# Optimization experiments

Measured on AMD Instinct MI355X. Metric: run time of the kernel, lower is better.

## Reference

```python
"""Hybrid bidirectional encoder layer.

Each layer has two residual sub-layers:
  1. RMSNorm -> one combined input projection whose columns are partitioned among
     a bidirectional multi-scale retention branch (RetNet, chunkwise form, rotary
     positions, decay gamma^|n-m|) and a bidirectional HGRN2 branch (state-expanded
     gated linear recurrence, chunkwise form, separate forget gates per direction,
     learned per-layer lower bound). Each branch is normalised per head, output
     gated, projected to D_MODEL, and the branches are merged by per-channel sigmoid
     gates computed from the normalised input, followed by one output projection.
  2. RMSNorm -> gated MLP with a centred depthwise convolution (width 3) on the
     activation path (ConvFFN / MixFFN).
A final RMSNorm closes the trunk. The same weights process two request groups.

Inputs:  x_prompt (BATCH, SEQ, D_MODEL), x_sample (DEC_BATCH, DEC_SEQ, D_MODEL)
Outputs: (y_prompt (BATCH, SEQ, D_MODEL), y_sample (DEC_BATCH, DEC_SEQ, D_MODEL))
"""
import jax
import jax.numpy as jnp
from jax import lax
import numpy as np

D_MODEL = 1024
BATCH = 16
SEQ = 2048
DEPTH = 1
DEC_BATCH = 8
DEC_SEQ = 4096

RET_HEADS = 8
RET_DK = 64
RET_DV = 64
RET_WIDTH = RET_HEADS * RET_DV
RET_CHUNK = 128
ROPE_BASE = 10000.0
HG_HEADS = 4
HG_DK = 128
HG_DV = 128
HG_KDIM = HG_HEADS * HG_DK
HG_WIDTH = HG_HEADS * HG_DV
HG_CHUNK = 64
HG_SUB = 8
D_FF = 2816
CONV_W = 3
EPS = 1e-6
IN_SPLITS = (RET_HEADS * RET_DK, RET_HEADS * RET_DK, RET_WIDTH, RET_WIDTH,
             HG_KDIM, HG_KDIM, HG_KDIM, HG_WIDTH, HG_WIDTH, D_MODEL, D_MODEL)
D_IN = 2 * RET_HEADS * RET_DK + 2 * RET_WIDTH + 3 * HG_KDIM + 2 * HG_WIDTH + 2 * D_MODEL
F32 = jnp.float32


def rmsnorm(x, w):
    xf = x.astype(F32)
    y = xf * lax.rsqrt(jnp.mean(xf * xf, axis=-1, keepdims=True) + EPS)
    return (y * w.astype(F32)).astype(x.dtype)


def head_rms(o):
    return o * lax.rsqrt(jnp.mean(o * o, axis=-1, keepdims=True) + EPS)


def split_heads(t, n_heads):
    b, l, _ = t.shape
    return t.reshape(b, l, n_heads, -1).transpose(0, 2, 1, 3).astype(F32)


def merge_heads(t):
    b, h, l, d = t.shape
    return t.transpose(0, 2, 1, 3).reshape(b, l, h * d)


def to_chunks(t, c):
    b, h, l, d = t.shape
    return t.reshape(b, h, l // c, c, d)


def flip_seq(t):
    return jnp.flip(t, axis=2)


def rotary(x):
    l, d = x.shape[-2], x.shape[-1]
    half = d // 2
    inv_freq = ROPE_BASE ** (-jnp.arange(half, dtype=F32) / half)
    ang = jnp.arange(l, dtype=F32)[:, None] * inv_freq[None, :]
    cos, sin = jnp.cos(ang), jnp.sin(ang)
    x1, x2 = x[..., :half], x[..., half:]
    return jnp.concatenate([x1 * cos - x2 * sin, x1 * sin + x2 * cos], axis=-1)


def chunk_state_scan(decay, ds):
    def step(s, inp):
        a, d = inp
        return a * s + d, s
    _, prev = lax.scan(step, jnp.zeros(ds.shape[1:], ds.dtype), (decay, ds))
    return prev


def retention_dir(q, k, v, log_gamma, inclusive):
    C = RET_CHUNK
    qc, kc, vc = to_chunks(q, C), to_chunks(k, C), to_chunks(v, C)
    idx = jnp.arange(C, dtype=F32)
    lg = log_gamma[:, None, None]
    diff = idx[:, None] - idx[None, :]
    mask = (diff >= 0) if inclusive else (diff > 0)
    dmat = jnp.where(mask, jnp.exp(jnp.where(mask, diff, 0.0) * lg), 0.0)
    scores = jnp.einsum('bhnid,bhnjd->bhnij', qc, kc) * dmat[None, :, None]
    o_intra = jnp.einsum('bhnij,bhnje->bhnie', scores, vc)
    k_w = kc * jnp.exp((C - 1.0 - idx)[:, None] * lg)[None, :, None]
    ds = jnp.einsum('bhncd,bhnce->bhnde', k_w, vc)
    ds_n = jnp.moveaxis(ds, 2, 0)
    decay = jnp.broadcast_to(jnp.exp(C * log_gamma)[None, None, :, None, None],
                             (ds_n.shape[0], 1, ds_n.shape[2], 1, 1))
    prev = jnp.moveaxis(chunk_state_scan(decay, ds_n), 0, 2)
    q_w = qc * jnp.exp((idx + 1.0)[:, None] * lg)[None, :, None]
    o_cross = jnp.einsum('bhncd,bhnde->bhnce', q_w, prev)
    return (o_intra + o_cross).reshape(v.shape)


def hgrn2_dir(q, k, v, g):
    C, c = HG_CHUNK, HG_SUB
    ns = C // c
    qc, kc, vc, gc = [to_chunks(t, C) for t in (q, k, v, g)]
    b = jnp.cumsum(gc, axis=-2)
    b_last = b[..., -1:, :]
    ds = jnp.einsum('bhncd,bhnce->bhnde', kc * jnp.exp(b_last - b), vc)
    decay = jnp.swapaxes(jnp.moveaxis(jnp.exp(b_last), 2, 0), -1, -2)
    prev = jnp.moveaxis(chunk_state_scan(decay, jnp.moveaxis(ds, 2, 0)), 0, 2)
    o_cross = jnp.einsum('bhncd,bhnde->bhnce', qc * jnp.exp(b), prev)
    sh = qc.shape[:3] + (ns, c, qc.shape[-1])
    qs, ks, bs = qc.reshape(sh), kc.reshape(sh), b.reshape(sh)
    vs = vc.reshape(qc.shape[:3] + (ns, c, vc.shape[-1]))
    b_start = jnp.concatenate([jnp.zeros_like(bs[..., :1, -1:, :]), bs[..., :-1, -1:, :]],
                              axis=-3)
    q_t = qs * jnp.exp(bs - b_start)
    before = jnp.arange(C)[None, :] < (jnp.arange(ns) * c)[:, None]
    rel = b_start - b[..., None, :, :]
    k_t = kc[..., None, :, :] * jnp.where(before[:, :, None], jnp.exp(jnp.minimum(rel, 0.0)), 0.0)
    a_inter = jnp.einsum('bhnaid,bhnajd->bhnaij', q_t, k_t)
    o_inter = jnp.einsum('bhnaij,bhnje->bhnaie', a_inter, vc)
    tri = jnp.arange(c)[:, None] >= jnp.arange(c)[None, :]
    rel_d = bs[..., :, None, :] - bs[..., None, :, :]
    dec = jnp.where(tri[..., None], jnp.exp(jnp.minimum(rel_d, 0.0)), 0.0)
    a_diag = jnp.einsum('bhnaid,bhnajd,bhnaijd->bhnaij', qs, ks, dec)
    o_diag = jnp.einsum('bhnaij,bhnaje->bhnaie', a_diag, vs)
    o_sub = (o_inter + o_diag).reshape(vc.shape)
    return (o_cross + o_sub).reshape(v.shape)


def token_mixer(hn, w_in, lb, w_ret_norm, w_hg_norm, w_ret_up, w_hg_up, w_out):
    dt = hn.dtype
    proj = hn @ w_in
    offsets = np.cumsum(IN_SPLITS)[:-1].tolist()
    rq, rk, rv, rg, hq, hf_fwd, hf_bwd, hi, hg, ga, gb = jnp.split(proj, offsets, axis=-1)

    q = rotary(split_heads(rq, RET_HEADS))
    k = rotary(split_heads(rk, RET_HEADS)) * RET_DK ** -0.5
    v = split_heads(rv, RET_HEADS)
    log_gamma = jnp.log(1.0 - 2.0 ** (-5.0 - jnp.arange(RET_HEADS, dtype=F32)))
    o_ret = (retention_dir(q, k, v, log_gamma, True)
             + flip_seq(retention_dir(flip_seq(q), flip_seq(k), flip_seq(v), log_gamma, False)))
    ret = merge_heads(head_rms(o_ret)) * w_ret_norm.astype(F32) * jax.nn.silu(rg.astype(F32))

    q2 = jax.nn.silu(split_heads(hq, HG_HEADS))
    i2 = split_heads(hi, HG_HEADS)

    def forget(pre, lower):
        f = lower + (1.0 - lower) * jax.nn.sigmoid(pre.astype(F32))
        return split_heads(1.0 - f, HG_HEADS), split_heads(jnp.log(f), HG_HEADS)

    k_f, g_f = forget(hf_fwd, lb[0])
    k_b, g_b = forget(hf_bwd, lb[1])
    o_hg = (hgrn2_dir(q2, k_f, i2, g_f)
            + flip_seq(hgrn2_dir(flip_seq(q2), flip_seq(k_b), flip_seq(i2), flip_seq(g_b))))
    hgo = merge_heads(head_rms(o_hg)) * w_hg_norm.astype(F32) * jax.nn.silu(hg.astype(F32))

    merged = (jax.nn.sigmoid(ga.astype(F32)) * (ret.astype(dt) @ w_ret_up).astype(F32)
              + jax.nn.sigmoid(gb.astype(F32)) * (hgo.astype(dt) @ w_hg_up).astype(F32))
    return merged.astype(dt) @ w_out


def conv_ffn(hn, w_ffn_in, conv_w, conv_b, w_ffn_down):
    dt = hn.dtype
    u, v = jnp.split(hn @ w_ffn_in, 2, axis=-1)
    pad = CONV_W // 2
    up = jnp.pad(u, ((0, 0), (pad, pad), (0, 0)))
    L = u.shape[1]
    uc = conv_b
    for t in range(CONV_W):
        uc = uc + up[:, t:t + L] * conv_w[t]
    return (jax.nn.gelu(uc) * v).astype(dt) @ w_ffn_down


def encode(x, w_in, lower_bounds, w_ret_norm, w_hg_norm, w_ret_up, w_hg_up, w_out,
           norm_mix, norm_ffn, w_ffn_in, conv_w, conv_b, w_ffn_down, norm_final):
    lbs = jnp.cumsum(jax.nn.softmax(lower_bounds.astype(F32), axis=0), axis=0)
    h = x
    for l in range(DEPTH):
        h = h + token_mixer(rmsnorm(h, norm_mix[l]), w_in[l], lbs[l], w_ret_norm[l],
                            w_hg_norm[l], w_ret_up[l], w_hg_up[l], w_out[l])
        h = h + conv_ffn(rmsnorm(h, norm_ffn[l]), w_ffn_in[l], conv_w[l], conv_b[l],
                         w_ffn_down[l])
    return rmsnorm(h, norm_final)


def setup_inputs(seed: int = 0) -> dict:
    key = jax.random.key(seed)
    ks = jax.random.split(key, 16)

    def dense(k, shape, fan_in):
        return jax.random.normal(k, shape, F32) * fan_in ** -0.5

    def gain(k, shape):
        return 1.0 + 0.02 * jax.random.normal(k, shape, F32)

    return {
        "x_prompt": jax.random.normal(ks[0], (BATCH, SEQ, D_MODEL), F32),
        "x_sample": jax.random.normal(ks[1], (DEC_BATCH, DEC_SEQ, D_MODEL), F32),
        "w_in": dense(ks[2], (DEPTH, D_MODEL, D_IN), D_MODEL),
        "lower_bounds": 0.1 * jax.random.normal(ks[3], (DEPTH + 1, 2, HG_KDIM), F32),
        "w_ret_norm": gain(ks[4], (DEPTH, RET_WIDTH)),
        "w_hg_norm": gain(ks[5], (DEPTH, HG_WIDTH)),
        "w_ret_up": dense(ks[6], (DEPTH, RET_WIDTH, D_MODEL), RET_WIDTH),
        "w_hg_up": dense(ks[7], (DEPTH, HG_WIDTH, D_MODEL), HG_WIDTH),
        "w_out": dense(ks[8], (DEPTH, D_MODEL, D_MODEL), D_MODEL),
        "norm_mix": gain(ks[9], (DEPTH, D_MODEL)),
        "norm_ffn": gain(ks[10], (DEPTH, D_MODEL)),
        "w_ffn_in": dense(ks[11], (DEPTH, D_MODEL, 2 * D_FF), D_MODEL),
        "conv_w": dense(ks[12], (DEPTH, CONV_W, D_FF), CONV_W),
        "conv_b": 0.01 * jax.random.normal(ks[13], (DEPTH, D_FF), F32),
        "w_ffn_down": dense(ks[14], (DEPTH, D_FF, D_MODEL), D_FF),
        "norm_final": gain(ks[15], (D_MODEL,)),
    }


def reference(x_prompt, x_sample, w_in, lower_bounds, w_ret_norm, w_hg_norm, w_ret_up,
              w_hg_up, w_out, norm_mix, norm_ffn, w_ffn_in, conv_w, conv_b, w_ffn_down,
              norm_final):
    y_prompt = encode(x_prompt, w_in, lower_bounds, w_ret_norm, w_hg_norm, w_ret_up, w_hg_up,
                      w_out, norm_mix, norm_ffn, w_ffn_in, conv_w, conv_b, w_ffn_down,
                      norm_final)
    y_sample = encode(x_sample, w_in, lower_bounds, w_ret_norm, w_hg_norm, w_ret_up, w_hg_up,
                      w_out, norm_mix, norm_ffn, w_ffn_in, conv_w, conv_b, w_ffn_down,
                      norm_final)
    return (y_prompt, y_sample)
```

## Files before the change

kernel.hip:

```cpp
#include <hip/hip_runtime.h>
#include <hip/hip_cooperative_groups.h>
#include <cstdio>
#include <cstdint>
namespace cg = cooperative_groups;

#ifndef MK_COOP
#define MK_COOP 1
#endif

#define LAS __attribute__((address_space(3)))
#define DI __device__ __forceinline__
typedef unsigned short bf16_t;
typedef short bf16x8 __attribute__((ext_vector_type(8)));
typedef float f32x4 __attribute__((ext_vector_type(4)));
typedef unsigned u32x4 __attribute__((ext_vector_type(4)));
typedef unsigned u32x2 __attribute__((ext_vector_type(2)));

constexpr int D = 1024, DIN = 6656, DFF = 2816, NFF2 = 5632;
constexpr int MH = 32768;
constexpr float EPS = 1e-6f;
constexpr int NTHREADS = 512;
constexpr int C_RQ = 0, C_RK = 512, C_RV = 1024, C_RG = 1536, C_HQ = 2048, C_HFF = 2560, C_HFB = 3072, C_HI = 3584, C_HG = 4096, C_GA = 4608, C_GB = 5632;

__device__ __forceinline__ float lg2gamma(int h) {
    float r = -0.04580368961312479f;
    r = h == 1 ? -0.02272007650008353f : r; r = h == 2 ? -0.011315313227834146f : r; r = h == 3 ? -0.005646563141142063f : r;
    r = h == 4 ? -0.0028205190623786626f : r; r = h == 5 ? -0.0014095702546713536f : r; r = h == 6 ? -0.0007046129765893727f : r; r = h == 7 ? -0.0003522634716290214f : r;
    return r;
}

constexpr size_t MiB = 1u << 20;
constexpr size_t WS_OML = 0;
constexpr size_t WS_ROT = 1 * MiB;
constexpr size_t WS_WIN = 2 * MiB;
constexpr size_t WS_WR = 15 * MiB;
constexpr size_t WS_WH = 16 * MiB;
constexpr size_t WS_WO = 17 * MiB;
constexpr size_t WS_WF = 19 * MiB;
constexpr size_t WS_WD = 30 * MiB;
constexpr size_t WS_HN = 36 * MiB;
constexpr size_t WS_SS1 = 164 * MiB;
constexpr size_t WS_SS2 = 168 * MiB;
constexpr size_t WS_HE = 168 * MiB;
constexpr size_t WS_RSRAW = 170 * MiB;
constexpr size_t WS_RST = 202 * MiB;
constexpr size_t WS_HST = 234 * MiB;
constexpr size_t WS_PJ = 362 * MiB;
constexpr size_t WS_GT = 650 * MiB;
constexpr size_t WS_G = 426 * MiB;
constexpr size_t WS_RET = 778 * MiB;
constexpr size_t WS_MG = 170 * MiB;
constexpr size_t WS_A2 = 298 * MiB;
constexpr size_t WS_SIDE = 970 * MiB;
constexpr size_t WS_END = 990 * MiB;

constexpr size_t WS_CNT = 131072;
constexpr size_t WS_BAR = 65536;
constexpr size_t PJ_HG0 = (size_t)2048 * MH, PJ_G0 = (size_t)4608 * MH;
__host__ __device__ __forceinline__ size_t pj_ret(int stream, int hd) { return ((size_t)(stream * 8 + hd) * MH) * 64; }
__host__ __device__ __forceinline__ size_t pj_hg(int stream, int hd) { return PJ_HG0 + ((size_t)(stream * 4 + hd) * MH) * 128; }
constexpr int LDS_BYTES = 147456;
constexpr int LDS_BARW = 147456 - 64;

DI float bf2f(unsigned short b) { return __uint_as_float((unsigned)b << 16); }
DI float bflo(unsigned u) { return __uint_as_float(u << 16); }
DI float bfhi(unsigned u) { return __uint_as_float(u & 0xffff0000u); }
typedef __bf16 bf16v2_t __attribute__((ext_vector_type(2)));
DI unsigned pk2(float lo, float hi) { bf16v2_t v; v[0] = (__bf16)lo; v[1] = (__bf16)hi; return __builtin_bit_cast(unsigned, v); }
DI unsigned short f2bf(float f) { return (unsigned short)(pk2(f, 0.f) & 0xffffu); }
DI float sigm(float x) { return __builtin_amdgcn_rcpf(1.f + __builtin_amdgcn_exp2f(-1.4426950408889634f * x)); }
DI f32x4 sig4_exp2(f32x4 t) {
    f32x4 d;
#pragma unroll
    for (int j = 0; j < 4; ++j) d[j] = 1.f + __builtin_amdgcn_exp2f(fminf(t[j], 28.853900817779268f));
    const float p01 = d[0] * d[1], p23 = d[2] * d[3];
    const float rr = __builtin_amdgcn_rcpf(p01 * p23);
    const float r01 = rr * p23, r23 = rr * p01;
    return (f32x4){r01 * d[1], r01 * d[0], r23 * d[3], r23 * d[2]};
}
DI int opaque(int x) { asm volatile("" : "+v"(x)); return x; }
DI float wave_sum(float v) {
#pragma unroll
    for (int o = 1; o < 64; o <<= 1) v += __shfl_xor(v, o);
    return v;
}
// ... 127 lines not shown
        cur = nxt; cA = nA; cB = nB; ++ui;
        if constexpr (ALIGN_EPI) { if (wr == 1) PG8_BAR; }
    }
    PG8_WAIT_V(0);
    if constexpr (!ALIGN_EPI) { if (wr == 0) PG8_BAR; }
    PG8_BAR;
#undef PG8_SA
#undef PG8_SB
#undef PG8_STAGE
#undef PG8_LDA
#undef PG8_LDB
#undef PG8_MMA
#undef PG8_WAIT_V
#undef PG8_WAIT_L
#undef PG8_BAR
#undef PG8_SCHED
}
}
using pg8::Unit;

typedef f32x4 AccT[2][2][4][2];

struct EpiProj {
    static constexpr bool PERM = true, MIDK = false;
    bf16_t* O; const float* rot; const float* oml; int Lmask;
    DI void operator()(const AccT& acc, const Unit& u, int wr, int wc, int fr, int fq) const {
        const int pn = u.pn;
        const int row0 = u.pm * 256 + wr * 64 + fr;
        size_t base[2]; int rp;
#pragma unroll
        for (int bj = 0; bj < 2; ++bj) {
            if (pn < 8) { rp = 64; base[bj] = pj_ret(pn >> 1, (pn & 1) * 4 + bj * 2 + (wc >> 1)) + (wc & 1) * 32 + 8 * fq; }
            else if (pn < 18) { rp = 128; base[bj] = pj_hg((pn - 8) >> 1, (pn & 1) * 2 + bj) + wc * 32 + 8 * fq; }
            else { rp = 2048; base[bj] = PJ_G0 + (size_t)(Lmask >> 11) * MH * 2048 + (size_t)((pn - 18) * 256 + bj * 128 + wc * 32 + 8 * fq); }
        }
        int mode;
        if (pn < 4) mode = 4; else if (pn < 6) mode = 0; else if (pn < 10) mode = 1; else if (pn < 14) mode = 3; else if (pn < 16) mode = 0; else if (pn < 18) mode = 1; else mode = 2;
        if (mode == 4) {
            const float sc = pn < 2 ? 1.f : 0.125f;
            const int fi = 16 * (wc & 1) + 4 * fq;
#pragma unroll
            for (int ai = 0; ai < 2; ++ai)
#pragma unroll
                for (int m = 0; m < 4; ++m) {
                    const int row = row0 + ai * 128 + m * 16; const int pos = row & Lmask;
                    const f32x4 cs = *(const f32x4*)(rot + pos * 32 + fi) * sc, sn = *(const f32x4*)(rot + 4096 * 32 + pos * 32 + fi) * sc;
#pragma unroll
                    for (int bj = 0; bj < 2; ++bj) {
                        const f32x4 x1 = acc[ai][bj][m][0], x2 = acc[ai][bj][m][1];
                        const f32x4 o1 = x1 * cs - x2 * sn, o2 = x1 * sn + x2 * cs;
                        *(u32x4*)(O + base[bj] + (size_t)row * rp) = pack8(o1, o2);
                    }
                }
        } else if (mode == 0) {
#pragma unroll
            for (int ai = 0; ai < 2; ++ai)
#pragma unroll
                for (int m = 0; m < 4; ++m) {
                    const size_t row = (size_t)(row0 + ai * 128 + m * 16);
#pragma unroll
                    for (int bj = 0; bj < 2; ++bj) *(u32x4*)(O + base[bj] + row * rp) = pack8(acc[ai][bj][m][0], acc[ai][bj][m][1]);
                }
        } else if (mode == 2) {
#pragma unroll
            for (int ai = 0; ai < 2; ++ai)
#pragma unroll
                for (int m = 0; m < 4; ++m) {
// ... 23 lines not shown
                    const size_t row = (size_t)(row0 + ai * 128 + m * 16);
#pragma unroll
                    for (int bj = 0; bj < 2; ++bj) {
                        f32x4 y[2];
#pragma unroll
                        for (int n = 0; n < 2; ++n) {
                            const f32x4 x = acc[ai][bj][m][n];
                            const f32x4 sg = sig4_exp2(x * sgn);
                            y[n] = ((mode == 1) ? x : om[bj][n]) * sg;
                        }
                        *(u32x4*)(O + base[bj] + row * rp) = pack8(y[0], y[1]);
                    }
                }
        }
    }
};

struct EpiRes {
    static constexpr bool PERM = true, MIDK = false;
    const float* base0; const float* base1; float* out; bf16_t* a2; float* ss;
    DI void operator()(const AccT& acc, const Unit& u, int wr, int wc, int fr, int fq) const {
        const int row0 = u.pm * 256 + wr * 64 + fr, col0 = u.pn * 256 + wc * 32 + 8 * fq;
        const float* base = u.pm < MH / 256 ? base0 : base1 - (size_t)MH * D;
#pragma unroll
        for (int ai = 0; ai < 2; ++ai)
#pragma unroll
            for (int m = 0; m < 4; ++m) {
                const size_t row = (size_t)(row0 + ai * 128 + m * 16);
                float s = 0.f;
#pragma unroll
                for (int bj = 0; bj < 2; ++bj) {
                    const float* bp = base + row * D + col0 + bj * 128;
                    const f32x4 h0 = *(const f32x4*)bp + acc[ai][bj][m][0], h1 = *(const f32x4*)(bp + 4) + acc[ai][bj][m][1];
                    float* op = out + row * D + col0 + bj * 128;
                    *(f32x4*)op = h0; *(f32x4*)(op + 4) = h1;
                    if (a2) *(u32x4*)(a2 + row * D + col0 + bj * 128) = pack8(h0, h1);
                    s += (h0[0] * h0[0] + h0[1] * h0[1]) + (h0[2] * h0[2] + h0[3] * h0[3]) + (h1[0] * h1[0] + h1[1] * h1[1]) + (h1[2] * h1[2] + h1[3] * h1[3]);
                }
                s += __shfl_xor(s, 16); s += __shfl_xor(s, 32);
                if (fq == 0) ss[row * 16 + u.pn * 4 + wc] = s;
            }
    }
};

template <int CTRL> DI float dpp_mov(float x) { return __builtin_bit_cast(float, __builtin_amdgcn_update_dpp(0, __builtin_bit_cast(int, x), CTRL, 0xf, 0xf, false)); }
template <int CTRL> DI f32x4 dpp4(const f32x4 x) { return (f32x4){dpp_mov<CTRL>(x[0]), dpp_mov<CTRL>(x[1]), dpp_mov<CTRL>(x[2]), dpp_mov<CTRL>(x[3])}; }
template <int CTRL> DI float dpp_movo(float old, float x) { return __builtin_bit_cast(float, __builtin_amdgcn_update_dpp(__builtin_bit_cast(int, old), __builtin_bit_cast(int, x), CTRL, 0xf, 0xf, false)); }
template <int CTRL> DI f32x4 dpp4o(const f32x4 o, const f32x4 x) { return (f32x4){dpp_movo<CTRL>(o[0], x[0]), dpp_movo<CTRL>(o[1], x[1]), dpp_movo<CTRL>(o[2], x[2]), dpp_movo<CTRL>(o[3], x[3])}; }
DI float gelu_tanh(float x) { const float z = 1.5957691216057308f * (x + 0.044715f * x * x * x); return x * sigm(z); }
DI f32x4 gelu_tanh4(f32x4 x) { const f32x4 t = (x + (x * x * x) * 0.044715f) * (-1.5957691216057308f * 1.4426950408889634f); return x * sig4_exp2(t); }
struct EpiFfn {
    static constexpr bool PERM = true, MIDK = false;
    const float* ss; const float* cw; const float* cb; bf16_t* G; float* SIDE; LAS float* HAL;
    DI void operator()(AccT& acc, const Unit& u, int wr, int wc, int fr, int fq) const {
        const int row0 = u.pm * 256 + wr * 64 + fr, c0 = wc * 32 + 8 * fq, f0 = u.pn * 128 + c0;
        LAS float* RSL = HAL + 1024;
        { const int t = opaque(threadIdx.x);
          if (t < 256) { const f32x4* sp = (const f32x4*)(ss + (size_t)(u.pm * 256 + t) * 16); const f32x4 s4 = (sp[0] + sp[1]) + (sp[2] + sp[3]);
                         RSL[t] = rsqrtf(((s4[0] + s4[1]) + (s4[2] + s4[3])) * (1.f / D) + EPS); } }
        asm volatile("s_waitcnt lgkmcnt(0)" ::: "memory"); __builtin_amdgcn_s_barrier(); asm volatile("" ::: "memory");
#pragma unroll
        for (int ai = 0; ai < 2; ++ai)
#pragma unroll
            for (int m = 0; m < 4; ++m) {
                const float rs = RSL[ai * 128 + wr * 64 + m * 16 + fr];
#pragma unroll
                for (int bj = 0; bj < 2; ++bj)
#pragma unroll
                    for (int n = 0; n < 2; ++n) acc[ai][bj][m][n] = acc[ai][bj][m][n] * rs;
// ... 41 lines not shown
                if (m == 3 && b == 3 && fr == 15) {
                    float* sd = SIDE + ((size_t)(u.pm * 2 + 1) * 3) * DFF + f0;
#pragma unroll
                    for (int n = 0; n < 2; ++n) { *(f32x4*)(sd + 4 * n) = x[n]; *(f32x4*)(sd + DFF + 4 * n) = acc[ai][0][m][n]; *(f32x4*)(sd + 2 * DFF + 4 * n) = acc[ai][1][m][n]; }
                }
            }
        }
    }
};
DI void ffn_fixup_phase(const float* __restrict__ SIDE, const float* __restrict__ cw, bf16_t* __restrict__ G, int gtid, int NT) {
    constexpr int NCH = DFF / 8;
    for (int idx = gtid; idx < (2 * MH / 256) * 2 * NCH; idx += NT) {
        const int ci = idx % NCH, pw = idx / NCH, which = pw & 1, pm = pw >> 1, f0 = 8 * ci;
        const int row = 256 * pm + (which ? 255 : 0), L = row < MH ? 2048 : 4096, pos = row & (L - 1);
        const float* sd = SIDE + ((size_t)(pm * 2 + which) * 3) * DFF + f0;
        const bool has = which ? (pos != L - 1) : (pos != 0);
        const float* nb = SIDE + ((size_t)((which ? pm + 1 : pm - 1) * 2 + (which ? 0 : 1)) * 3 + 1) * DFF + f0;
        const float* wg = cw + (which ? 2 * DFF : 0) + f0;
        f32x4 y[2];
#pragma unroll
        for (int n = 0; n < 2; ++n) {
            f32x4 x = *(const f32x4*)(sd + 4 * n); const f32x4 vv = *(const f32x4*)(sd + 2 * DFF + 4 * n);
            if (has) x = x + *(const f32x4*)(wg + 4 * n) * *(const f32x4*)(nb + 4 * n);
#pragma unroll
            for (int j = 0; j < 4; ++j) y[n][j] = gelu_tanh(x[j]) * vv[j];
        }
        *(u32x4*)(G + (size_t)row * DFF + f0) = pack8(y[0], y[1]);
    }
}


struct EpiFinal {
    static constexpr bool PERM = true, MIDK = false;
    const float* base; float* out; const float* wfin; float* xs; unsigned* cnt; LAS unsigned char* lx;
    DI void operator()(AccT& acc, const Unit& u, int wr, int wc, int fr, int fq) const {
        LAS float* PT = (LAS float*)lx; LAS float* ST = (LAS float*)(lx + 4096); volatile LAS unsigned* FL = (volatile LAS unsigned*)(lx + 4096 + 1024);
        const int row0 = u.pm * 256 + wr * 64 + fr, col0 = u.pn * 256 + wc * 32 + 8 * fq;
        const int tid = opaque(threadIdx.x), lane = tid & 63, wid = __builtin_amdgcn_readfirstlane(tid >> 6);
#pragma unroll
        for (int ai = 0; ai < 2; ++ai)
#pragma unroll
            for (int m = 0; m < 4; ++m) {
                const size_t row = (size_t)(row0 + ai * 128 + m * 16);
                float s = 0.f;
#pragma unroll
                for (int bj = 0; bj < 2; ++bj) {
                    const float* bp = base + row * D + col0 + bj * 128;
                    const f32x4 h0 = *(const f32x4*)bp + acc[ai][bj][m][0], h1 = *(const f32x4*)(bp + 4) + acc[ai][bj][m][1];
                    acc[ai][bj][m][0] = h0; acc[ai][bj][m][1] = h1;
                    s += (h0[0] * h0[0] + h0[1] * h0[1]) + (h0[2] * h0[2] + h0[3] * h0[3]) + (h1[0] * h1[0] + h1[1] * h1[1]) + (h1[2] * h1[2] + h1[3] * h1[3]);
                }
                s += __shfl_xor(s, 16); s += __shfl_xor(s, 32);
                if (fq == 0) PT[(ai * 128 + wr * 64 + m * 16 + fr) * 4 + wc] = s;
            }
        asm volatile("s_waitcnt lgkmcnt(0)" ::: "memory"); __builtin_amdgcn_s_barrier(); asm volatile("" ::: "memory");
        const int prow = wid * 32 + (lane & 31);
        if (lane < 32) {
            const float tot = (PT[prow * 4 + 0] + PT[prow * 4 + 1]) + (PT[prow * 4 + 2] + PT[prow * 4 + 3]);
            __hip_atomic_store(xs + ((size_t)(u.pm * 256 + prow) * 4 + u.pn), tot, __ATOMIC_RELAXED, __HIP_MEMORY_SCOPE_AGENT);
        }
        asm volatile("s_waitcnt vmcnt(0)" ::: "memory");
        if (lane == 0) __hip_atomic_fetch_add(cnt + 64 * u.pm, 1u, __ATOMIC_RELAXED, __HIP_MEMORY_SCOPE_AGENT);
        if (wid == 0) {
            unsigned spins = 0;
            for (;;) {
                if ((unsigned)__builtin_amdgcn_readfirstlane(__hip_atomic_load(cnt + 64 * u.pm, __ATOMIC_RELAXED, __HIP_MEMORY_SCOPE_AGENT)) >= 32u) break;
                if (++spins > (1u << 22)) break;
                __builtin_amdgcn_s_sleep(2);
            }
            __builtin_amdgcn_fence(__ATOMIC_ACQUIRE, "agent");
            if (lane == 0) FL[0] = 1u;
        }
        asm volatile("s_waitcnt vmcnt(0) lgkmcnt(0)" ::: "memory"); __builtin_amdgcn_s_barrier(); asm volatile("" ::: "memory");
        if (lane < 32) {
            const float* sl = xs + (size_t)(u.pm * 256 + prow) * 4;
            const float t0 = __hip_atomic_load(sl + 0, __ATOMIC_RELAXED, __HIP_MEMORY_SCOPE_AGENT), t1 = __hip_atomic_load(sl + 1, __ATOMIC_RELAXED, __HIP_MEMORY_SCOPE_AGENT);
            const float t2 = __hip_atomic_load(sl + 2, __ATOMIC_RELAXED, __HIP_MEMORY_SCOPE_AGENT), t3 = __hip_atomic_load(sl + 3, __ATOMIC_RELAXED, __HIP_MEMORY_SCOPE_AGENT);
            ST[prow] = rsqrtf(((t0 + t1) + (t2 + t3)) * (1.f / D) + EPS);
        }
        asm volatile("s_waitcnt vmcnt(0) lgkmcnt(0)" ::: "memory"); __builtin_amdgcn_s_barrier(); asm volatile("" ::: "memory");
        f32x4 wv[2][2];
#pragma unroll
        for (int bj = 0; bj < 2; ++bj)
#pragma unroll
            for (int n = 0; n < 2; ++n) wv[bj][n] = *(const f32x4*)(wfin + col0 + bj * 128 + 4 * n);
#pragma unroll
        for (int ai = 0; ai < 2; ++ai)
#pragma unroll
            for (int m = 0; m < 4; ++m) {
                const int rl = ai * 128 + wr * 64 + m * 16 + fr; const float rs = ST[rl];
                float* op = out + (size_t)(u.pm * 256 + rl) * D + col0;
#pragma unroll
                for (int bj = 0; bj < 2; ++bj) { *(f32x4*)(op + bj * 128) = acc[ai][bj][m][0] * rs * wv[bj][0]; *(f32x4*)(op + bj * 128 + 4) = acc[ai][bj][m][1] * rs * wv[bj][1]; }
            }
    }
};


struct EpiMerge2 {
    static constexpr bool PERM = true, MIDK = true;
    const bf16_t* GT; bf16_t* MG;
    DI void mid(AccT& acc, const Unit& u, int wr, int wc, int fr, int fq) const {
        fr = opaque(fr); fq = opaque(fq);
        const int row0 = u.pm * 256 + wr * 64 + fr, col0 = u.pn * 256 + wc * 32 + 8 * fq;
#pragma unroll
        for (int ai = 0; ai < 2; ++ai)
#pragma unroll
            for (int m = 0; m < 4; ++m) {
                const size_t row = (size_t)(row0 + ai * 128 + m * 16);
#pragma unroll
                for (int bj = 0; bj < 2; ++bj) {
                    f32x4 a0, a1, b0, b1;
                    unpack8(*(const u32x4*)(GT + row * 2048 + col0 + bj * 128), a0, a1);
                    unpack8(*(const u32x4*)(GT + row * 2048 + 1024 + col0 + bj * 128), b0, b1);
#pragma unroll
                    for (int j = 0; j < 4; ++j) { a0[j] *= __builtin_amdgcn_rcpf(fmaxf(b0[j], 1e-30f)); a1[j] *= __builtin_amdgcn_rcpf(fmaxf(b1[j], 1e-30f)); }
                    acc[ai][bj][m][0] = acc[ai][bj][m][0] * a0; acc[ai][bj][m][1] = acc[ai][bj][m][1] * a1;
                }
                asm volatile("" ::: "memory");
            }
    }
    DI void operator()(const AccT& acc, const Unit& u, int wr, int wc, int fr, int fq) const {
        const int row0 = u.pm * 256 + wr * 64 + fr, col0 = u.pn * 256 + wc * 32 + 8 * fq;
#pragma unroll
        for (int ai = 0; ai < 2; ++ai)
#pragma unroll
            for (int m = 0; m < 4; ++m) {
                const size_t row = (size_t)(row0 + ai * 128 + m * 16);
#pragma unroll
                for (int bj = 0; bj < 2; ++bj) {
                    f32x4 b0, b1; unpack8(*(const u32x4*)(GT + row * 2048 + 1024 + col0 + bj * 128), b0, b1);
#pragma unroll
                    for (int j = 0; j < 4; ++j) { b0[j] = fmaxf(b0[j], 1e-30f); b1[j] = fmaxf(b1[j], 1e-30f); }
                    *(u32x4*)(MG + row * D + col0 + bj * 128) = pack8(acc[ai][bj][m][0] * b0, acc[ai][bj][m][1] * b1);
                }
            }
    }
};

template <int MAP> DI int src_col(int p) {
    if (MAP == 1) { if (p < 1024) { const int w = p & 63; const int d = 32 * ((w >> 2) & 1) + 16 * (w >> 5) + 4 * ((w >> 3) & 3) + (w & 3); return (p & ~63) + d; } return p; }
    if (MAP == 2) { const int j = p >> 8, hf = (p >> 7) & 1, c = p & 127; return hf * DFF + 128 * j + c; }
    return p;
}
template <int MAP> DI void p0_item(const float* __restrict__ W, int K, int Nsrc, bf16_t* __restrict__ WT, const float* __restrict__ ks, LAS float* scr, int item, int nblk, int lane, int ldw = 0, int koff = 0) {
    if (ldw == 0) ldw = K;
    const int kb = item / nblk, nb = item % nblk, k0 = 64 * kb, n0 = 32 * nb;
    const int sc = src_col<MAP>(n0 + (lane & 31));
#pragma unroll 8
    for (int i = 0; i < 32; ++i) { const int kk = 2 * i + (lane >> 5); float v = W[(size_t)(k0 + kk) * Nsrc + sc]; if (ks) v *= ks[k0 + kk]; scr[kk * 33 + (lane & 31)] = v; }
    asm volatile("s_waitcnt lgkmcnt(0)" ::: "memory");
    const int c = lane & 7;
#pragma unroll
    for (int j = 0; j < 4; ++j) { const int n = (lane >> 3) + 8 * j; const LAS float* s = scr + (8 * c) * 33 + n;
        u32x4 o; o.x = pk2(s[0 * 33], s[1 * 33]); o.y = pk2(s[2 * 33], s[3 * 33]); o.z = pk2(s[4 * 33], s[5 * 33]); o.w = pk2(s[6 * 33], s[7 * 33]);
        *(u32x4*)(WT + (size_t)(n0 + n) * ldw + koff + k0 + 8 * c) = o; }
    asm volatile("s_waitcnt lgkmcnt(0)" ::: "memory");
}
DI void rms_row_bf16(const float* __restrict__ xrow, const float* __restrict__ w, bf16_t* __restrict__ orow, int lane) {
    const f32x4* xr = (const f32x4*)xrow + lane; f32x4 v[4]; float s = 0.f;
#pragma unroll
    for (int j = 0; j < 4; ++j) { v[j] = xr[64 * j]; s += (v[j][0] * v[j][0] + v[j][1] * v[j][1]) + (v[j][2] * v[j][2] + v[j][3] * v[j][3]); }
    const float rs = rsqrtf(wave_sum(s) * (1.f / D) + EPS);
    u32x2* o8 = (u32x2*)orow + lane;
// ... 373 lines not shown
        if ((++sp & 255u) == 0u) { if (xb_ld(&bar[XB_TMO])) break; if (sp > XB_SPIN_CAP) { atomicAdd(&bar[XB_TMO], 1u); break; } }
    }
    nloc = mine > 0u ? mine : 1u; nx = cnt > 0u ? cnt : 1u;
}
__device__ __forceinline__ void xcd_barrier(const XcdBarrier& b) {
    asm volatile("s_waitcnt vmcnt(0)" ::: "memory");
    __syncthreads();
    if (threadIdx.x == 0) {
        unsigned* bar = b.bar;
        __builtin_amdgcn_s_waitcnt(0);
        unsigned nloc = b.st[0], nx = b.st[1];
        if (nloc == 0u) { xcd_barrier_complete(bar, b.x, nloc, nx); b.st[0] = nloc; b.st[1] = nx; }
        const unsigned old = xb_add(&bar[XB_XSUB(b.x)], 1u);
        const unsigned gen = old / nloc;
        if (old + 1u == (gen + 1u) * nloc) {
            __builtin_amdgcn_fence(__ATOMIC_RELEASE, "agent");
            asm volatile("s_waitcnt vmcnt(0)" ::: "memory");
            const unsigned og = xb_add(&bar[XB_TOP], 1u);
            const unsigned tg = og / nx;
            if (og + 1u == (tg + 1u) * nx) xb_add(&bar[XB_TOPGEN], 1u);
            else XB_SPIN(xb_ld(&bar[XB_TOPGEN]) == tg, bar);
            __builtin_amdgcn_fence(__ATOMIC_ACQUIRE, "agent");
            xb_add(&bar[XB_XGEN(b.x)], 1u);
            asm volatile("s_waitcnt vmcnt(0)" ::: "memory");
        } else {
            XB_SPIN(xb_ld(&bar[XB_XGEN(b.x)]) == gen, bar);
            __builtin_amdgcn_fence(__ATOMIC_ACQUIRE, "agent");
            asm volatile("s_waitcnt vmcnt(0)" ::: "memory");
        }
    }
    __syncthreads();
}
struct Args { const float* in[16]; float* out; unsigned char* ws; int lo, hi; };
constexpr int NPHASE = 14;

template <bool COOP>
__global__ void __launch_bounds__(NTHREADS) fwd(Args a) {
    extern __shared__ __attribute__((aligned(16))) unsigned char lds_raw[];
    LAS unsigned char* lds = (LAS unsigned char*)lds_raw;
    const int G = gridDim.x, bid = blockIdx.x;
    const int NT = G * NTHREADS, NGW = G * 8;
    unsigned char* ws = a.ws;
    float* OML = (float*)(ws + WS_OML); float* ROT = (float*)(ws + WS_ROT);
    bf16_t* WIN = (bf16_t*)(ws + WS_WIN); bf16_t* WR = (bf16_t*)(ws + WS_WR); bf16_t* WH = (bf16_t*)(ws + WS_WH); bf16_t* WO = (bf16_t*)(ws + WS_WO);
    bf16_t* WF = (bf16_t*)(ws + WS_WF); bf16_t* WD = (bf16_t*)(ws + WS_WD); bf16_t* HN = (bf16_t*)(ws + WS_HN);
    float* SS1 = (float*)(ws + WS_SS1); float* SS2 = (float*)(ws + WS_SS2); float* HE = (float*)(ws + WS_HE);
    bf16_t* RSRAW = (bf16_t*)(ws + WS_RSRAW); bf16_t* RST = (bf16_t*)(ws + WS_RST); bf16_t* HST = (bf16_t*)(ws + WS_HST);
    bf16_t* PJ = (bf16_t*)(ws + WS_PJ); bf16_t* GB = (bf16_t*)(ws + WS_G);
    bf16_t* RET = (bf16_t*)(ws + WS_RET); bf16_t* MG = (bf16_t*)(ws + WS_MG); bf16_t* A2 = (bf16_t*)(ws + WS_A2); float* SIDE = (float*)(ws + WS_SIDE);
    const int lo = a.lo, hi = a.hi;
    XcdBarrier xbar; xbar.bar = (unsigned*)(ws + WS_BAR); xbar.x = 0; xbar.st = nullptr;
    if (COOP) {
        volatile LAS unsigned* stw = (volatile LAS unsigned*)(lds + LDS_BARW);
        if (threadIdx.x < 2) stw[threadIdx.x] = 0u;
        __syncthreads();
        xbar = xcd_barrier_post((unsigned*)(ws + WS_BAR), stw);
    }
    int seq = 0;
#ifndef MK_MASK
#define MK_MASK 0xfff
#endif
#define PH_BEGIN(k) if (((MK_MASK >> (k)) & 1) && lo <= seq && seq < hi) { \
    const int tid = opaque(threadIdx.x), lane = tid & 63, wid = __builtin_amdgcn_readfirstlane(tid >> 6); \
    const int gtid = bid * NTHREADS + tid, gw = bid * 8 + wid; (void)lane; (void)gtid; (void)gw;
#define PH_END   if (COOP && seq + 1 < hi) { if (lo < 0) cg::this_grid().sync(); else xcd_barrier(xbar); } } ++seq;

    PH_BEGIN(0)
// ... 25 lines not shown
#pragma unroll
            for (int j = 0; j < 4; ++j) { s0 += (v0[j][0] * v0[j][0] + v0[j][1] * v0[j][1]) + (v0[j][2] * v0[j][2] + v0[j][3] * v0[j][3]); s1 += (v1[j][0] * v1[j][0] + v1[j][1] * v1[j][1]) + (v1[j][2] * v1[j][2] + v1[j][3] * v1[j][3]); }
            const float r0 = rsqrtf(wave_sum(s0) * (1.f / D) + EPS), r1 = rsqrtf(wave_sum(s1) * (1.f / D) + EPS);
            u32x2* o0 = (u32x2*)(HN + (size_t)m * D) + lane; u32x2* o1 = (u32x2*)(HN + (size_t)(MH + m) * D) + lane;
#pragma unroll
            for (int j = 0; j < 4; ++j) { const f32x4 wv = ((const f32x4*)a.in[9])[lane + 64 * j]; const f32x4 y0 = v0[j] * r0 * wv, y1 = v1[j] * r1 * wv;
                u32x2 p0; p0.x = pk2(y0[0], y0[1]); p0.y = pk2(y0[2], y0[3]); o0[64 * j] = p0; u32x2 p1; p1.x = pk2(y1[0], y1[1]); p1.y = pk2(y1[2], y1[3]); o1[64 * j] = p1; }
        }
    PH_END

    for (int g = 0; g < 2; ++g) {
        const int L = g ? 4096 : 2048, nseq = g ? 8 : 16;
        const float* xin = a.in[g]; float* outh = a.out + (size_t)g * MH * D;
        bf16_t* DSRAW = (bf16_t*)outh;
        PH_BEGIN(1)
            pg8::Gemm gm{HN + (size_t)g * MH * D, WIN, MH, DIN, D}; pg8::StaticOrder S; S.init(MH, DIN, G, bid);
            EpiProj E{PJ, ROT, OML, L - 1};
            pg8::gemm_phase<EpiProj, pg8::StaticOrder, true, true>(lds, gm, S, E);
        PH_END
        PH_BEGIN(2)
            if (wid >= 4) __builtin_amdgcn_s_setprio(1);
            { u32x4 R[6]; hgs_fetch(R, PJ, bid, tid);
              for (int it = bid; it < 2048; it += G) hg_state_item(lds, PJ, DSRAW, HE, it, it + G < 2048 ? it + G : -1, R, tid, lane, wid); }
            { u32x4 R[4]; rts_fetch(R, PJ, bid, tid);
              for (int it = bid; it < 2048; it += G) ret_state_item(lds, PJ, RSRAW, it, it + G < 2048 ? it + G : -1, R, tid, lane, wid); }
            __builtin_amdgcn_s_setprio(0);
        PH_END
        PH_BEGIN(3)
            scan_phase(DSRAW, HE, HST, RSRAW, RST, nseq, L, gtid, NT);
        PH_END
        PH_BEGIN(4)
            if (wid >= 4) __builtin_amdgcn_s_setprio(1);
            { u32x4 R[8]; hgo_fetch(R, PJ, bid, tid);
              for (int it = bid; it < 2048; it += G) hg_out_item(lds, PJ, HST, a.in[5], (bf16_t*)a.out + (size_t)g * MH * D, it, it + G < 2048 ? it + G : -1, R, tid, lane, wid); }
            { u32x4 R[6]; rto_fetch(R, PJ, bid, tid);
              for (int it = bid; it < 2048; it += G) ret_out_item(lds, PJ, RST, a.in[4], (bf16_t*)a.out + (size_t)g * MH * D, it, it + G < 2048 ? it + G : -1, R, tid, lane, wid); }
            __builtin_amdgcn_s_setprio(0);
        PH_END
        if (g == 1) {
        PH_BEGIN(5)
            pg8::Gemm gm{(const bf16_t*)a.out, WR, 2 * MH, D, D}; pg8::StaticOrder S; S.init(2 * MH, D, G, bid);
            EpiMerge2 E{PJ + PJ_G0, MG};
            pg8::gemm_phase<EpiMerge2, pg8::StaticOrder, true, true>(lds, gm, S, E);
        PH_END
        }
    }
    {
        const int g = 0; (void)g;
        PH_BEGIN(7)
            pg8::Gemm gm{MG, WO, 2 * MH, D, D}; pg8::StaticOrder S; S.init(2 * MH, D, G, bid);
            EpiRes E{a.in[0], a.in[1], a.out, A2, SS1};
            pg8::gemm_phase<EpiRes, pg8::StaticOrder, true, true>(lds, gm, S, E);
        PH_END
        PH_BEGIN(8)
            pg8::Gemm gm{A2, WF, 2 * MH, NFF2, D}; pg8::StaticOrder S; S.init(2 * MH, NFF2, G, bid);
            EpiFfn E{SS1, a.in[12], a.in[13], GB, SIDE, (LAS float*)(lds + 131072)};
            pg8::gemm_phase<EpiFfn, pg8::StaticOrder, true, true>(lds, gm, S, E);
        PH_END
        PH_BEGIN(9)
            ffn_fixup_phase(SIDE, a.in[12], GB, gtid, NT);
        PH_END
        PH_BEGIN(10)
            pg8::Gemm gm{GB, WD, 2 * MH, D, DFF}; pg8::StaticOrder S; S.init(2 * MH, D, G, bid);
            EpiFinal E{a.out, a.out, a.in[15], SS2, (unsigned*)(ws + WS_CNT), lds + 131072 + 4096};
            pg8::gemm_phase<EpiFinal, pg8::StaticOrder, true, true>(lds, gm, S, E);
        PH_END
    }
#undef PH_BEGIN
#undef PH_END
}

extern "C" void kernel_launch(void* const* d_in, const int* in_sizes, int n_in, void* d_out, int out_size, void* d_ws, size_t ws_size, hipStream_t stream) {
    static int grid = 0;
    if (grid == 0) {
        if (n_in != 16 || ws_size < WS_END) { fprintf(stderr, "kernel_launch: unexpected inputs (n_in %d, ws %zu)\n", n_in, ws_size); grid = -1; return; }
        int dev = 0, cus = 0, per_cu = 0;
        hipGetDevice(&dev); hipDeviceGetAttribute(&cus, hipDeviceAttributeMultiprocessorCount, dev);
#if MK_COOP
        hipFuncSetAttribute((const void*)fwd<true>, hipFuncAttributeMaxDynamicSharedMemorySize, LDS_BYTES);
#endif
#if !MK_COOP
        hipFuncSetAttribute((const void*)fwd<false>, hipFuncAttributeMaxDynamicSharedMemorySize, LDS_BYTES);
#endif
        hipOccupancyMaxActiveBlocksPerMultiprocessor(&per_cu, (const void*)fwd<(MK_COOP != 0)>, NTHREADS, LDS_BYTES);
        if (per_cu < 1) { fprintf(stderr, "kernel_launch: occupancy query says %d blocks per CU\n", per_cu); per_cu = 1; }
        (void)hipGetLastError();
        grid = cus * 1;
    }
    if (grid < 0) return;
    Args a{};
    for (int i = 0; i < 16; ++i) a.in[i] = (const float*)d_in[i];
    a.out = (float*)d_out; a.ws = (unsigned char*)d_ws;
#if MK_COOP
    (void)hipMemsetAsync((char*)d_ws + WS_BAR, 0, 131072, stream);
    a.lo = 0; a.hi = NPHASE;
    void* args[] = {&a};
    hipError_t e = hipLaunchCooperativeKernel((const void*)fwd<true>, dim3(grid), dim3(NTHREADS), args, LDS_BYTES, stream);
// ... 6 lines not shown
```

Measured before the change: 3.209 ms.

## Run merge GEMM per group and drop fp32 residual round-trip through output

The merge GEMM now runs once per request group on a dedicated RET buffer, instead of once over both groups with the retention and HGRN outputs staged in the final output buffer. The gate projection is written to a single shared PJ slot rather than a per-group slot. The residual epilogue now writes only the bf16 copy of the residual stream, and the final GEMM epilogue reads that bf16 residual instead of an fp32 copy. This cuts fp32 write and read traffic and workspace use, at the cost of an extra phase and grid barrier, smaller merge GEMMs, and residual precision reduced to bf16.

```diff
diff --git a/kernel.hip b/kernel.hip
--- a/kernel.hip
+++ b/kernel.hip
@@ -46,11 +46,10 @@
 constexpr size_t WS_RST = 202 * MiB;
 constexpr size_t WS_HST = 234 * MiB;
 constexpr size_t WS_PJ = 362 * MiB;
-constexpr size_t WS_GT = 650 * MiB;
-constexpr size_t WS_G = 426 * MiB;
+constexpr size_t WS_G = 362 * MiB;
 constexpr size_t WS_RET = 778 * MiB;
-constexpr size_t WS_MG = 170 * MiB;
-constexpr size_t WS_A2 = 298 * MiB;
+constexpr size_t WS_MG = 842 * MiB;
+constexpr size_t WS_A2 = 170 * MiB;
 constexpr size_t WS_SIDE = 970 * MiB;
 constexpr size_t WS_END = 990 * MiB;
 
@@ -244,7 +243,7 @@
         for (int bj = 0; bj < 2; ++bj) {
             if (pn < 8) { rp = 64; base[bj] = pj_ret(pn >> 1, (pn & 1) * 4 + bj * 2 + (wc >> 1)) + (wc & 1) * 32 + 8 * fq; }
             else if (pn < 18) { rp = 128; base[bj] = pj_hg((pn - 8) >> 1, (pn & 1) * 2 + bj) + wc * 32 + 8 * fq; }
-            else { rp = 2048; base[bj] = PJ_G0 + (size_t)(Lmask >> 11) * MH * 2048 + (size_t)((pn - 18) * 256 + bj * 128 + wc * 32 + 8 * fq); }
+            else { rp = 2048; base[bj] = PJ_G0 + (pn - 18) * 256 + bj * 128 + wc * 32 + 8 * fq; }
         }
         int mode;
         if (pn < 4) mode = 4; else if (pn < 6) mode = 0; else if (pn < 10) mode = 1; else if (pn < 14) mode = 3; else if (pn < 16) mode = 0; else if (pn < 18) mode = 1; else mode = 2;
@@ -334,9 +333,7 @@
                 for (int bj = 0; bj < 2; ++bj) {
                     const float* bp = base + row * D + col0 + bj * 128;
                     const f32x4 h0 = *(const f32x4*)bp + acc[ai][bj][m][0], h1 = *(const f32x4*)(bp + 4) + acc[ai][bj][m][1];
-                    float* op = out + row * D + col0 + bj * 128;
-                    *(f32x4*)op = h0; *(f32x4*)(op + 4) = h1;
-                    if (a2) *(u32x4*)(a2 + row * D + col0 + bj * 128) = pack8(h0, h1);
+                    *(u32x4*)(a2 + row * D + col0 + bj * 128) = pack8(h0, h1);
                     s += (h0[0] * h0[0] + h0[1] * h0[1]) + (h0[2] * h0[2] + h0[3] * h0[3]) + (h1[0] * h1[0] + h1[1] * h1[1]) + (h1[2] * h1[2] + h1[3] * h1[3]);
                 }
                 s += __shfl_xor(s, 16); s += __shfl_xor(s, 32);
@@ -444,7 +441,7 @@
 
 struct EpiFinal {
     static constexpr bool PERM = true, MIDK = false;
-    const float* base; float* out; const float* wfin; float* xs; unsigned* cnt; LAS unsigned char* lx;
+    const bf16_t* base; float* out; const float* wfin; float* xs; unsigned* cnt; LAS unsigned char* lx;
     DI void operator()(AccT& acc, const Unit& u, int wr, int wc, int fr, int fq) const {
         LAS float* PT = (LAS float*)lx; LAS float* ST = (LAS float*)(lx + 4096); volatile LAS unsigned* FL = (volatile LAS unsigned*)(lx + 4096 + 1024);
         const int row0 = u.pm * 256 + wr * 64 + fr, col0 = u.pn * 256 + wc * 32 + 8 * fq;
@@ -457,8 +454,8 @@
                 float s = 0.f;
 #pragma unroll
                 for (int bj = 0; bj < 2; ++bj) {
-                    const float* bp = base + row * D + col0 + bj * 128;
-                    const f32x4 h0 = *(const f32x4*)bp + acc[ai][bj][m][0], h1 = *(const f32x4*)(bp + 4) + acc[ai][bj][m][1];
+                    f32x4 r0, r1; unpack8(*(const u32x4*)(base + row * D + col0 + bj * 128), r0, r1);
+                    const f32x4 h0 = r0 + acc[ai][bj][m][0], h1 = r1 + acc[ai][bj][m][1];
                     acc[ai][bj][m][0] = h0; acc[ai][bj][m][1] = h1;
                     s += (h0[0] * h0[0] + h0[1] * h0[1]) + (h0[2] * h0[2] + h0[3] * h0[3]) + (h1[0] * h1[0] + h1[1] * h1[1]) + (h1[2] * h1[2] + h1[3] * h1[3]);
                 }
@@ -511,7 +508,7 @@
 
 struct EpiMerge2 {
     static constexpr bool PERM = true, MIDK = true;
-    const bf16_t* GT; bf16_t* MG;
+    const bf16_t* PJ; bf16_t* MG;
     DI void mid(AccT& acc, const Unit& u, int wr, int wc, int fr, int fq) const {
         fr = opaque(fr); fq = opaque(fq);
         const int row0 = u.pm * 256 + wr * 64 + fr, col0 = u.pn * 256 + wc * 32 + 8 * fq;
@@ -523,8 +520,8 @@
 #pragma unroll
                 for (int bj = 0; bj < 2; ++bj) {
                     f32x4 a0, a1, b0, b1;
-                    unpack8(*(const u32x4*)(GT + row * 2048 + col0 + bj * 128), a0, a1);
-                    unpack8(*(const u32x4*)(GT + row * 2048 + 1024 + col0 + bj * 128), b0, b1);
+                    unpack8(*(const u32x4*)(PJ + PJ_G0 + row * 2048 + col0 + bj * 128), a0, a1);
+                    unpack8(*(const u32x4*)(PJ + PJ_G0 + row * 2048 + 1024 + col0 + bj * 128), b0, b1);
 #pragma unroll
                     for (int j = 0; j < 4; ++j) { a0[j] *= __builtin_amdgcn_rcpf(fmaxf(b0[j], 1e-30f)); a1[j] *= __builtin_amdgcn_rcpf(fmaxf(b1[j], 1e-30f)); }
                     acc[ai][bj][m][0] = acc[ai][bj][m][0] * a0; acc[ai][bj][m][1] = acc[ai][bj][m][1] * a1;
@@ -541,7 +538,7 @@
                 const size_t row = (size_t)(row0 + ai * 128 + m * 16);
 #pragma unroll
                 for (int bj = 0; bj < 2; ++bj) {
-                    f32x4 b0, b1; unpack8(*(const u32x4*)(GT + row * 2048 + 1024 + col0 + bj * 128), b0, b1);
+                    f32x4 b0, b1; unpack8(*(const u32x4*)(PJ + PJ_G0 + row * 2048 + 1024 + col0 + bj * 128), b0, b1);
 #pragma unroll
                     for (int j = 0; j < 4; ++j) { b0[j] = fmaxf(b0[j], 1e-30f); b1[j] = fmaxf(b1[j], 1e-30f); }
                     *(u32x4*)(MG + row * D + col0 + bj * 128) = pack8(acc[ai][bj][m][0] * b0, acc[ai][bj][m][1] * b1);
@@ -981,7 +978,7 @@
     __syncthreads();
 }
 struct Args { const float* in[16]; float* out; unsigned char* ws; int lo, hi; };
-constexpr int NPHASE = 14;
+constexpr int NPHASE = 15;
 
 template <bool COOP>
 __global__ void __launch_bounds__(NTHREADS) fwd(Args a) {
@@ -1073,18 +1070,16 @@
         PH_BEGIN(4)
             if (wid >= 4) __builtin_amdgcn_s_setprio(1);
             { u32x4 R[8]; hgo_fetch(R, PJ, bid, tid);
-              for (int it = bid; it < 2048; it += G) hg_out_item(lds, PJ, HST, a.in[5], (bf16_t*)a.out + (size_t)g * MH * D, it, it + G < 2048 ? it + G : -1, R, tid, lane, wid); }
+              for (int it = bid; it < 2048; it += G) hg_out_item(lds, PJ, HST, a.in[5], RET, it, it + G < 2048 ? it + G : -1, R, tid, lane, wid); }
             { u32x4 R[6]; rto_fetch(R, PJ, bid, tid);
-              for (int it = bid; it < 2048; it += G) ret_out_item(lds, PJ, RST, a.in[4], (bf16_t*)a.out + (size_t)g * MH * D, it, it + G < 2048 ? it + G : -1, R, tid, lane, wid); }
+              for (int it = bid; it < 2048; it += G) ret_out_item(lds, PJ, RST, a.in[4], RET, it, it + G < 2048 ? it + G : -1, R, tid, lane, wid); }
             __builtin_amdgcn_s_setprio(0);
         PH_END
-        if (g == 1) {
         PH_BEGIN(5)
-            pg8::Gemm gm{(const bf16_t*)a.out, WR, 2 * MH, D, D}; pg8::StaticOrder S; S.init(2 * MH, D, G, bid);
-            EpiMerge2 E{PJ + PJ_G0, MG};
+            pg8::Gemm gm{RET, WR, MH, D, D}; pg8::StaticOrder S; S.init(MH, D, G, bid);
+            EpiMerge2 E{PJ, MG + (size_t)g * MH * D};
             pg8::gemm_phase<EpiMerge2, pg8::StaticOrder, true, true>(lds, gm, S, E);
         PH_END
-        }
     }
     {
         const int g = 0; (void)g;
@@ -1103,7 +1098,7 @@
         PH_END
         PH_BEGIN(10)
             pg8::Gemm gm{GB, WD, 2 * MH, D, DFF}; pg8::StaticOrder S; S.init(2 * MH, D, G, bid);
-            EpiFinal E{a.out, a.out, a.in[15], SS2, (unsigned*)(ws + WS_CNT), lds + 131072 + 4096};
+            EpiFinal E{A2, a.out, a.in[15], SS2, (unsigned*)(ws + WS_CNT), lds + 131072 + 4096};
             pg8::gemm_phase<EpiFinal, pg8::StaticOrder, true, true>(lds, gm, S, E);
         PH_END
     }
```

Measured after the change: 3.106 ms. 3.2% less time.
